# Optimization experiments

Hardware: AMD Instinct MI355X
Metric: run time of the kernel (lower is better)

Reference implementation:

```python
"""One inference step of a 2-layer hybrid decoder trunk (Hymba-style parallel head groups).

Each layer: h = RMSNorm(x); one combined input projection h @ w_in whose columns are split into
  * group A (Conformer convolution module, CONV_DIM channels): GLU -> causal depthwise conv (width 31)
    -> LayerNorm over channels (per token) -> swish
  * group B (RetNet multi-scale retention, RET_HEADS heads): rotary q/k, per-head decay gamma_h,
    chunkwise-recurrent retention, per-head GroupNorm, swish output gate
  outputs concatenated [A | B] -> one output projection w_out; residual add.
  Then h = RMSNorm(x); squared-ReLU MLP (4*D_MODEL); residual add. Final RMSNorm.

Inputs:
  x_prompt   (BATCH, SEQ, D_MODEL)            positions 0..SEQ-1, empty initial state
  x_sample   (DEC_BATCH, DEC_SEQ, D_MODEL)    positions PAST_LEN..PAST_LEN+DEC_SEQ-1
  cache_conv (DEPTH, DEC_BATCH, CONV_WIDTH-1, CONV_DIM)   last 30 GLU rows per layer
  state_ret  (DEPTH, DEC_BATCH, RET_HEADS, RET_HEAD_DIM, RET_HEAD_DIM)  retention state per layer
  weights stacked over DEPTH (final_norm_g: (D_MODEL,))
Returns the tuple:
  y_prompt            (BATCH, SEQ, D_MODEL)
  y_sample            (DEC_BATCH, DEC_SEQ, D_MODEL)
  new_conv_prompt     (DEPTH, BATCH, CONV_WIDTH-1, CONV_DIM)
  new_ret_prompt      (DEPTH, BATCH, RET_HEADS, RET_HEAD_DIM, RET_HEAD_DIM)
  new_conv_sample     (DEPTH, DEC_BATCH, CONV_WIDTH-1, CONV_DIM)
  new_ret_sample      (DEPTH, DEC_BATCH, RET_HEADS, RET_HEAD_DIM, RET_HEAD_DIM)
"""
import jax, jax.numpy as jnp
from jax import lax

D_MODEL = 1024
BATCH = 8
SEQ = 2048
DEPTH = 2
DEC_BATCH = 128
DEC_SEQ = 4
PAST_LEN = 16384

CONV_DIM = D_MODEL // 2
CONV_WIDTH = 31
RET_DIM = D_MODEL - CONV_DIM
RET_HEADS = 4
RET_HEAD_DIM = RET_DIM // RET_HEADS
RET_CHUNK = 128
D_FF = 4 * D_MODEL
ROPE_BASE = 10000.0
EPS = 1e-6
IN_COLS = 2 * CONV_DIM + 4 * RET_DIM


def rmsnorm(x, g):
    xf = x.astype(jnp.float32)
    y = xf * lax.rsqrt(jnp.mean(xf * xf, axis=-1, keepdims=True) + EPS)
    return (y * g.astype(jnp.float32)).astype(x.dtype)


def rotary(t, pos):
    half = t.shape[-1] // 2
    inv = ROPE_BASE ** (-jnp.arange(half, dtype=jnp.float32) / half)
    ang = pos[:, None] * inv[None, :]
    cos, sin = jnp.cos(ang), jnp.sin(ang)
    t1, t2 = t[..., :half], t[..., half:]
    return jnp.concatenate([t1 * cos - t2 * sin, t2 * cos + t1 * sin], axis=-1)


def retention_log_gamma():
    return jnp.log(1.0 - jnp.exp2(-5.0 - jnp.arange(RET_HEADS, dtype=jnp.float32)))


def retention_chunk(state, q, k, v, log_gamma):
    L = q.shape[2]
    idx = jnp.arange(L, dtype=jnp.float32)
    diff = idx[:, None] - idx[None, :]
    decay = jnp.where(diff[None] >= 0,
                      jnp.exp(log_gamma[:, None, None] * jnp.maximum(diff, 0.0)[None]), 0.0)
    scores = jnp.einsum('bhid,bhjd->bhij', q, k) * decay
    inner = jnp.einsum('bhij,bhjv->bhiv', scores, v)
    cross = jnp.einsum('bhid,bhdv->bhiv', q, state) * jnp.exp(log_gamma[:, None] * (idx + 1.0))[None, :, :, None]
    k_dec = k * jnp.exp(log_gamma[:, None] * (L - 1.0 - idx))[None, :, :, None]
    new_state = state * jnp.exp(log_gamma * L)[None, :, None, None] + jnp.einsum('bhjd,bhjv->bhdv', k_dec, v)
    return new_state, inner + cross


def retention(q, k, v, state):
    B, H, T, d = q.shape
    C = RET_CHUNK if T % RET_CHUNK == 0 else T
    n = T // C
    log_gamma = retention_log_gamma()

    def to_chunks(t):
        return t.reshape(B, H, n, C, t.shape[-1]).transpose(2, 0, 1, 3, 4)

    def step(s, qkv):
        return retention_chunk(s, qkv[0], qkv[1], qkv[2], log_gamma)

    final, outs = lax.scan(step, state, (to_chunks(q), to_chunks(k), to_chunks(v)))
    o = outs.transpose(1, 2, 0, 3, 4).reshape(B, H, T, v.shape[-1])
    return o, final


def mixer(h, conv_buf, ret_state, pos0, w_in, conv_w, conv_b, conv_ln_g, conv_ln_b, ret_gn_g, w_out):
    B, T, _ = h.shape
    proj = h @ w_in
    c0 = 2 * CONV_DIM
    a, b, q, k, v, g = jnp.split(proj, [CONV_DIM, c0, c0 + RET_DIM, c0 + 2 * RET_DIM, c0 + 3 * RET_DIM], axis=-1)

    glu = a * jax.nn.sigmoid(b)
    xp = jnp.concatenate([conv_buf.astype(glu.dtype), glu], axis=1)
    c = lax.conv_general_dilated(xp, conv_w[:, None, :].astype(xp.dtype), (1,), 'VALID',
                                 dimension_numbers=('NWC', 'WIO', 'NWC'),
                                 feature_group_count=CONV_DIM) + conv_b.astype(xp.dtype)
    new_buf = xp[:, -(CONV_WIDTH - 1):]
    cf = c.astype(jnp.float32)
    mu = jnp.mean(cf, axis=-1, keepdims=True)
    var = jnp.mean(jnp.square(cf - mu), axis=-1, keepdims=True)
    cn = (cf - mu) * lax.rsqrt(var + EPS) * conv_ln_g.astype(jnp.float32) + conv_ln_b.astype(jnp.float32)
    conv_out = jax.nn.silu(cn).astype(h.dtype)

    pos = pos0 + jnp.arange(T, dtype=jnp.float32)

    def heads(t):
        return t.reshape(B, T, RET_HEADS, RET_HEAD_DIM).transpose(0, 2, 1, 3).astype(jnp.float32)

    qh = rotary(heads(q), pos)
    kh = rotary(heads(k), pos) * (RET_HEAD_DIM ** -0.5)
    vh = heads(v)
    o, new_state = retention(qh, kh, vh, ret_state.astype(jnp.float32))
    omu = jnp.mean(o, axis=-1, keepdims=True)
    ovar = jnp.mean(jnp.square(o - omu), axis=-1, keepdims=True)
    on = ((o - omu) * lax.rsqrt(ovar + EPS)).transpose(0, 2, 1, 3).reshape(B, T, RET_DIM)
    ret_out = (on * ret_gn_g.astype(jnp.float32) * jax.nn.silu(g.astype(jnp.float32))).astype(h.dtype)

    y = jnp.concatenate([conv_out, ret_out], axis=-1) @ w_out
    return y, new_buf, new_state.astype(ret_state.dtype)


def trunk(x, conv_bufs, ret_states, pos0, norm1_g, w_in, conv_w, conv_b, conv_ln_g, conv_ln_b,
          ret_gn_g, w_out, norm2_g, w_up, w_down, final_norm_g):
    new_bufs, new_states = [], []
    for l in range(DEPTH):
        y, nb, ns = mixer(rmsnorm(x, norm1_g[l]), conv_bufs[l], ret_states[l], pos0, w_in[l], conv_w[l],
                          conv_b[l], conv_ln_g[l], conv_ln_b[l], ret_gn_g[l], w_out[l])
        x = x + y
        hf = rmsnorm(x, norm2_g[l]) @ w_up[l]
        x = x + jnp.square(jax.nn.relu(hf)) @ w_down[l]
        new_bufs.append(nb)
        new_states.append(ns)
    return rmsnorm(x, final_norm_g), jnp.stack(new_bufs), jnp.stack(new_states)


def setup_inputs(seed: int = 0) -> dict:
    key = jax.random.key(seed)
    ks = jax.random.split(key, 20)
    f32 = jnp.float32
    nrm = lambda k, s, sc: jax.random.normal(k, s, f32) * sc
    return {
        "x_prompt": nrm(ks[0], (BATCH, SEQ, D_MODEL), 1.0),
        "x_sample": nrm(ks[1], (DEC_BATCH, DEC_SEQ, D_MODEL), 1.0),
        "cache_conv": nrm(ks[2], (DEPTH, DEC_BATCH, CONV_WIDTH - 1, CONV_DIM), 0.5),
        "state_ret": nrm(ks[3], (DEPTH, DEC_BATCH, RET_HEADS, RET_HEAD_DIM, RET_HEAD_DIM), 0.5),
        "norm1_g": 1.0 + nrm(ks[4], (DEPTH, D_MODEL), 0.02),
        "w_in": nrm(ks[5], (DEPTH, D_MODEL, IN_COLS), D_MODEL ** -0.5),
        "conv_w": nrm(ks[6], (DEPTH, CONV_WIDTH, CONV_DIM), CONV_WIDTH ** -0.5),
        "conv_b": nrm(ks[7], (DEPTH, CONV_DIM), 0.02),
        "conv_ln_g": 1.0 + nrm(ks[8], (DEPTH, CONV_DIM), 0.02),
        "conv_ln_b": nrm(ks[9], (DEPTH, CONV_DIM), 0.02),
        "ret_gn_g": 1.0 + nrm(ks[10], (DEPTH, RET_DIM), 0.02),
        "w_out": nrm(ks[11], (DEPTH, D_MODEL, D_MODEL), D_MODEL ** -0.5),
        "norm2_g": 1.0 + nrm(ks[12], (DEPTH, D_MODEL), 0.02),
        "w_up": nrm(ks[13], (DEPTH, D_MODEL, D_FF), D_MODEL ** -0.5),
        "w_down": nrm(ks[14], (DEPTH, D_FF, D_MODEL), D_FF ** -0.5),
        "final_norm_g": 1.0 + nrm(ks[15], (D_MODEL,), 0.02),
    }


def reference(x_prompt, x_sample, cache_conv, state_ret, norm1_g, w_in, conv_w, conv_b, conv_ln_g,
              conv_ln_b, ret_gn_g, w_out, norm2_g, w_up, w_down, final_norm_g):
    conv0 = jnp.zeros((DEPTH, x_prompt.shape[0], CONV_WIDTH - 1, CONV_DIM), x_prompt.dtype)
    ret0 = jnp.zeros((DEPTH, x_prompt.shape[0], RET_HEADS, RET_HEAD_DIM, RET_HEAD_DIM), state_ret.dtype)
    y_prompt, new_conv_prompt, new_ret_prompt = trunk(
        x_prompt, conv0, ret0, 0.0, norm1_g, w_in, conv_w, conv_b, conv_ln_g, conv_ln_b,
        ret_gn_g, w_out, norm2_g, w_up, w_down, final_norm_g)
    y_sample, new_conv_sample, new_ret_sample = trunk(
        x_sample, cache_conv, state_ret, float(PAST_LEN), norm1_g, w_in, conv_w, conv_b, conv_ln_g,
        conv_ln_b, ret_gn_g, w_out, norm2_g, w_up, w_down, final_norm_g)
    return (y_prompt, y_sample, new_conv_prompt, new_ret_prompt, new_conv_sample, new_ret_sample)
```

## Files before the change

kernel.hip:

```cpp
#include <hip/hip_runtime.h>
#include <hip/hip_cooperative_groups.h>
#include <cstdio>
#include <cstdint>
namespace cg = cooperative_groups;
namespace pg8 {
#define PG8_LAS __attribute__((address_space(3)))
typedef unsigned short bf16_t;
typedef short bf16x8 __attribute__((ext_vector_type(8)));
typedef float f32x4 __attribute__((ext_vector_type(4)));
typedef unsigned u32x4 __attribute__((ext_vector_type(4)));
constexpr int BM = 256, BK = 64, HALF = 128, HTB = HALF * BK * 2  , STAGE_BYTES = 8 * HTB, NXCD = 8, WGM = 8;

__host__ __device__ __forceinline__ int lds_byte(int r, int c) { const int st = (r >> 4) * 2 + (c >> 5), rr = r & 15, cc = c & 31, ob = rr * 64 + cc * 2; return st * 1024 + (ob ^ (((ob >> 9) & 1) << 5)); }
__host__ __device__ __forceinline__ void stage_rc(int b, int& R, int& C) { const int st = b / 1024, sb = b % 1024, swz = sb ^ (((sb >> 9) & 1) << 5); R = (st >> 1) * 16 + swz / 64; C = (st & 1) * 32 + (swz % 64) / 2; }
__host__ __device__ __forceinline__ int perm32(int rho) { const int n = rho >> 4, i = rho & 15; return 8 * (i >> 2) + 4 * n + (i & 3); }

struct Unit { int pm, pn; };
struct Gemm { const bf16_t* A; const bf16_t* Bt; int M, N, K; };

struct StaticOrder {
    int nM, nN, nwg, G, c;
    __host__ __device__ void init(int M, int N, int G_, int c_) { nM = M / BM; nN = N / BM; nwg = nM * nN; G = G_; c = c_; }
    __host__ __device__ bool next(int i, Unit& u) const {
        const long L = (long)i * G + c; if (L >= nwg) return false;
// ... 127 lines not shown
}

#ifndef REP_P0
#define REP_P0 1
#endif
#ifndef REP_BIG
#define REP_BIG 1
#endif
#ifndef REP_SMALL
#define REP_SMALL 1
#endif
#ifndef REP_P2
#define REP_P2 1
#endif
#ifndef REP_P3
#define REP_P3 1
#endif
#define LAS __attribute__((address_space(3)))
typedef unsigned short bf16;
typedef float f32x4 __attribute__((ext_vector_type(4)));
typedef float f32x2 __attribute__((ext_vector_type(2)));
typedef unsigned u32x4 __attribute__((ext_vector_type(4)));
typedef unsigned u32x2 __attribute__((ext_vector_type(2)));
typedef short bf16x8 __attribute__((ext_vector_type(8)));
typedef short s16x4 __attribute__((ext_vector_type(4)));

constexpr int D = 1024, MP = 16384, MS = 512, M = MP + MS, SEQ = 2048, NIN = 3072, FF = 4096, CD = 512, NH = 4, HD = 128, CW = 31, NPOS = 2052;
constexpr float EPS = 1e-6f;
constexpr int NWAVES = 8, NTHREADS = 512;
constexpr int LDS_BYTES = 147456;
constexpr size_t MiB = 1u << 20;
constexpr size_t WS_CTL = 0, CTL_BYTES = 65536;
constexpr size_t WS_ROPE = 1 * MiB;
constexpr size_t WS_ZERO = 2 * MiB + 512 * 1024;
constexpr size_t WS_SSQ = 3 * MiB;
constexpr size_t WS_W = 4 * MiB, W_LAYER = 24 * MiB;
constexpr size_t W_IN = 0, W_OUT = 6 * MiB, W_UP = 8 * MiB, W_DN = 16 * MiB;
constexpr size_t WS_XN = 52 * MiB;
constexpr size_t WS_R1 = 85 * MiB;
constexpr size_t WS_H = WS_R1;
constexpr size_t ACT512 = (size_t)M * 512 * 2;
constexpr size_t WS_GLU = WS_R1, WS_Q = WS_GLU + ACT512, WS_K = WS_Q + ACT512, WS_V = WS_K + ACT512, WS_GATE = WS_V + ACT512;
constexpr size_t WS_MIX = WS_GATE + ACT512;
constexpr size_t WS_KV = WS_MIX + (size_t)M * 1024 * 2;
constexpr size_t WS_SB = WS_KV + 32 * MiB;
constexpr size_t WS_END = WS_SB + 16 * MiB;
static_assert(WS_END <= 256 * MiB, "ws map");
static_assert(WS_H + (size_t)M * FF * 2 <= WS_END, "ws map H");
constexpr size_t O_Y = 0, O_CP = (size_t)M * D, O_RP = O_CP + 2 * 8 * 30 * 512, O_CS = O_RP + 2 * 8 * 4 * 128 * 128, O_RS = O_CS + 2 * 128 * 30 * 512;

__device__ const float ROPE_INV[64] = {
1.0f, 0.865964353f, 0.749894202f, 0.649381638f, 0.562341332f, 0.486967534f, 0.421696514f, 0.365174115f, 0.316227764f, 0.273841977f, 0.237137377f, 0.2053525f, 0.177827939f, 0.153992653f, 0.133352146f, 0.115478195f, 0.100000001f, 0.0865964293f, 0.0749894232f, 0.0649381652f, 0.0562341325f, 0.0486967526f, 0.0421696492f, 0.0365174115f, 0.0316227749f, 0.0273841955f, 0.0237137377f, 0.0205352511f, 0.0177827943f, 0.0153992651f, 0.013335214f, 0.0115478197f, 0.00999999978f, 0.00865964312f, 0.00749894232f, 0.00649381615f, 0.00562341325f, 0.00486967526f, 0.00421696482f, 0.00365174119f, 0.00316227763f, 0.00273841969f, 0.00237137382f, 0.00205352507f, 0.00177827943f, 0.00153992651f, 0.00133352145f, 0.00115478202f, 0.00100000005f, 0.000865964335f, 0.000749894185f, 0.000649381604f, 0.000562341302f, 0.000486967532f, 0.000421696517f, 0.000365174114f, 0.000316227757f, 0.000273841957f, 0.00023713737f, 0.00020535251f, 0.00017782794f, 0.00015399266f, 0.00013335215f, 0.0001154782f
};

struct Args { const float* in[16]; float* out; unsigned char* ws; };

__device__ __forceinline__ float bf2f(unsigned short x) { return __uint_as_float(((unsigned)x) << 16); }
__device__ __forceinline__ float bflo(unsigned w) { return __uint_as_float(w << 16); }
__device__ __forceinline__ float bfhi(unsigned w) { return __uint_as_float(w & 0xffff0000u); }
typedef __bf16 bf16x2_t __attribute__((ext_vector_type(2)));
__device__ __forceinline__ unsigned pk_bf16(float lo, float hi) { const f32x2 v = {lo, hi}; return __builtin_bit_cast(unsigned, __builtin_convertvector(v, bf16x2_t)); }
__device__ __forceinline__ float wave_sum(float v) {
#pragma unroll
    for (int o = 1; o < 64; o <<= 1) v += __shfl_xor(v, o);
    return v;
}
__device__ __forceinline__ int ltid() { int t = threadIdx.x; asm volatile("" : "+v"(t)); return t; }
// ... 228 lines not shown
                        for (int fb = 0; fb < 4; ++fb) acc[fa][fb] = __builtin_amdgcn_mfma_f32_16x16x32_bf16(b[ks][fb], a[ks][fa], acc[fa][fb], 0, 0, 0);
            }
#undef SG_GLOAD_A
#undef SG_GLOAD_B
        }
        __syncthreads();
        LAS float* part = (LAS float*)lds + wave * (64 * SG_LD);
#pragma unroll
        for (int fa = 0; fa < 4; ++fa)
#pragma unroll
            for (int fb = 0; fb < 4; ++fb) *(LAS f32x4*)(part + (16 * fa + r) * SG_LD + 16 * fb + 4 * q) = acc[fa][fb];
        __syncthreads();
        if (RT == 1) {
            const int row = tid >> 3, s4 = (tid & 7) * 4;
            f32x4 va = (f32x4){0.f, 0.f, 0.f, 0.f}, vb = va;
#pragma unroll
            for (int w = 0; w < 8; ++w) { const LAS float* p = (const LAS float*)lds + w * (64 * SG_LD) + row * SG_LD + s4; va += *(const LAS f32x4*)p; vb += *(const LAS f32x4*)(p + 32); }
            E.small(rowbase + row, cg, s4, va, vb);
        } else {
            const int row = tid >> 2, rr = row & 63, hh = row >> 6;
#pragma unroll
            for (int j = 0; j < 2; ++j) {
                const int s4 = (tid & 3) * 4 + 16 * j;
                f32x4 va = (f32x4){0.f, 0.f, 0.f, 0.f}, vb = va;
#pragma unroll
                for (int w = 0; w < 4; ++w) { const LAS float* p = (const LAS float*)lds + (hh * 4 + w) * (64 * SG_LD) + rr * SG_LD + s4; va += *(const LAS f32x4*)p; vb += *(const LAS f32x4*)(p + 32); }
                E.small(rowbase + row, cg, s4, va, vb);
            }
        }
        __syncthreads();
    }
}

__device__ __forceinline__ int win_dest_row(int s) {
    if (s < 512) return ((s >> 7) << 8) + (s & 127);
    if (s < 1024) { const int t = s - 512; return ((t >> 7) << 8) + 128 + (t & 127); }
    if (s < 2048) { const int t = s - 1024; const int which = t >> 9, hd = (t >> 7) & 3, d = t & 127; return 1024 + which * 512 + (hd >> 1) * 256 + (d >> 6) * 128 + (hd & 1) * 64 + (d & 63); }
    return s;
}
__device__ __forceinline__ void p0_transpose_item(const float* W, const float* gk, int K, int N, bf16* WT, bool perm, LAS float* scr, int item, int lane) {
    const int nblk = N / 32, kb = item / nblk, nb = item % nblk, k0 = 64 * kb, n0 = 32 * nb;
#pragma unroll
    for (int i = 0; i < 32; ++i) { const int kk = 2 * i + (lane >> 5); const float gg = gk ? gk[k0 + kk] : 1.0f; scr[kk * 33 + (lane & 31)] = gg * __builtin_nontemporal_load(W + (size_t)(k0 + kk) * N + n0 + (lane & 31)); }
    asm volatile("s_waitcnt lgkmcnt(0)" ::: "memory");
    const int c = lane & 7;
    const int drow0 = perm ? win_dest_row(n0) : n0;
#pragma unroll
    for (int j = 0; j < 4; ++j) { const int n = (lane >> 3) + 8 * j; const LAS float* s = scr + (8 * c) * 33 + n;
        u32x4 o; o.x = pk_bf16(s[0 * 33], s[1 * 33]); o.y = pk_bf16(s[2 * 33], s[3 * 33]); o.z = pk_bf16(s[4 * 33], s[5 * 33]); o.w = pk_bf16(s[6 * 33], s[7 * 33]);
        *(u32x4*)(WT + (size_t)(drow0 + n) * K + k0 + 8 * c) = o; }
    asm volatile("s_waitcnt lgkmcnt(0)" ::: "memory");
}
__device__ __forceinline__ void sincos_acc(float ang, float& c, float& s) {
    const double a = (double)ang;
    const double kd = __builtin_rint(a * 0.63661977236758134308);
    double r = __builtin_fma(-kd, 1.57079632679489655800, a);
    r = __builtin_fma(-kd, 6.12323399573676603587e-17, r);
    const int n = ((int)kd) & 3;
    const double r2 = r * r;
    double sp = -1.0 / 1307674368000.0;
    sp = sp * r2 + 1.0 / 6227020800.0; sp = sp * r2 - 1.0 / 39916800.0; sp = sp * r2 + 1.0 / 362880.0; sp = sp * r2 - 1.0 / 5040.0; sp = sp * r2 + 1.0 / 120.0; sp = sp * r2 - 1.0 / 6.0; sp = sp * r2 + 1.0;
    const double sn = r * sp;
    double cp = 1.0 / 20922789888000.0;
    cp = cp * r2 - 1.0 / 87178291200.0; cp = cp * r2 + 1.0 / 479001600.0; cp = cp * r2 - 1.0 / 3628800.0; cp = cp * r2 + 1.0 / 40320.0; cp = cp * r2 - 1.0 / 720.0; cp = cp * r2 + 1.0 / 24.0; cp = cp * r2 - 0.5; cp = cp * r2 + 1.0;
    const double cs = cp;
    double so, co;
    if (n == 0) { so = sn; co = cs; } else if (n == 1) { so = cs; co = -sn; } else if (n == 2) { so = -sn; co = -cs; } else { so = -cs; co = sn; }
    c = (float)co; s = (float)so;
}

__device__ __forceinline__ void p0_prologue(const Args& a, LAS unsigned char* lds, int wave, int lane) {
    unsigned char* ws = a.ws;
    const int G = gridDim.x, gw = blockIdx.x * NWAVES + wave, NGW = G * NWAVES;
    const int gt = blockIdx.x * NTHREADS + threadIdx.x, NGT = G * NTHREADS;
    float* ssq = (float*)(ws + WS_SSQ);
    for (int i = gt; i < 4 * M; i += NGT) ssq[M + i] = 0.f;
    for (int i = gt; i < 30 * 512 / 2; i += NGT) ((unsigned*)(ws + WS_ZERO))[i] = 0u;
    f32x2* rope = (f32x2*)(ws + WS_ROPE);
    for (int i = gt; i < NPOS * 64; i += NGT) {
        const int p = i >> 6, dd = i & 63;
        const float pos = p < SEQ ? (float)p : (float)(16384 + (p - SEQ));
        const float ang = pos * ROPE_INV[dd];
        float c, s; sincos_acc(ang, c, s);
        rope[i] = (f32x2){c, s};
    }
    LAS float* scr = (LAS float*)(lds + wave * 16384);
    constexpr int I_IN = (D / 64) * (NIN / 32), I_O = (D / 64) * (D / 32), I_UP = (D / 64) * (FF / 32), I_DN = (FF / 64) * (D / 32), I_L = I_IN + I_O + I_UP + I_DN;
    for (int it = gw; it < 2 * I_L; it += NGW) {
        const int l = it / I_L; int r = it % I_L;
        unsigned char* wl = ws + WS_W + (size_t)l * W_LAYER;
        if (r < I_IN) { p0_transpose_item(a.in[5] + (size_t)l * D * NIN, a.in[4] + l * D, D, NIN, (bf16*)(wl + W_IN), true, scr, r, lane); continue; } r -= I_IN;
        if (r < I_O) { p0_transpose_item(a.in[11] + (size_t)l * D * D, nullptr, D, D, (bf16*)(wl + W_OUT), false, scr, r, lane); continue; } r -= I_O;
        if (r < I_UP) { p0_transpose_item(a.in[13] + (size_t)l * D * FF, a.in[12] + l * D, D, FF, (bf16*)(wl + W_UP), false, scr, r, lane); continue; } r -= I_UP;
        p0_transpose_item(a.in[14] + (size_t)l * FF * D, nullptr, FF, D, (bf16*)(wl + W_DN), false, scr, r, lane);
    }
    bf16* XN = (bf16*)(ws + WS_XN);
    for (int m = gw; m < M; m += 2 * NGW) {
        const int m2 = m + NGW; const bool has2 = m2 < M; const int mb = has2 ? m2 : m;
        const float* xa = m < MP ? a.in[0] + (size_t)m * D : a.in[1] + (size_t)(m - MP) * D;
        const float* xb = mb < MP ? a.in[0] + (size_t)mb * D : a.in[1] + (size_t)(mb - MP) * D;
        f32x4 va[4], vb[4];
#pragma unroll
        for (int j = 0; j < 4; ++j) { va[j] = __builtin_nontemporal_load((const f32x4*)(xa + 4 * lane + 256 * j)); vb[j] = __builtin_nontemporal_load((const f32x4*)(xb + 4 * lane + 256 * j)); }
        float sa = 0.f, sb = 0.f;
#pragma unroll
        for (int j = 0; j < 4; ++j) {
            sa += (va[j][0] * va[j][0] + va[j][1] * va[j][1]) + (va[j][2] * va[j][2] + va[j][3] * va[j][3]);
            sb += (vb[j][0] * vb[j][0] + vb[j][1] * vb[j][1]) + (vb[j][2] * vb[j][2] + vb[j][3] * vb[j][3]);
            u32x2 w; w.x = pk_bf16(va[j][0], va[j][1]); w.y = pk_bf16(va[j][2], va[j][3]);
            *(u32x2*)(XN + (size_t)m * D + 4 * lane + 256 * j) = w;
// ... 30 lines not shown
        float acc = bias;
#pragma unroll
        for (int k = 0; k < CW; ++k) acc += w[k] * in[t + k];
        co[t * 512 + c] = acc;
    }
    if (SAMPLE) {
#pragma unroll
        for (int jj = 0; jj < 30; ++jj) __builtin_nontemporal_store(in[jj + NT], out_conv + ((size_t)b * 30 + jj) * 512 + c);
    } else if (tt == SEQ / NT - 1) {
#pragma unroll
        for (int jj = 0; jj < 30; ++jj) __builtin_nontemporal_store(in[jj + NT], out_conv + ((size_t)b * 30 + jj) * 512 + c);
    }
    __syncthreads();
    for (int t = wave; t < NT; t += NWAVES) {
        const size_t row = SAMPLE ? (size_t)MP + 4 * b + t : (size_t)b * SEQ + t0 + t;
        f32x4 v0 = *(const LAS f32x4*)(co + t * 512 + lane * 8), v1 = *(const LAS f32x4*)(co + t * 512 + lane * 8 + 4);
        float s = (v0[0] + v0[1]) + (v0[2] + v0[3]) + (v1[0] + v1[1]) + (v1[2] + v1[3]);
        s = wave_sum(s);
        const float mean = s * (1.0f / 512.0f);
        v0 = v0 - mean; v1 = v1 - mean;
        float q = (v0[0] * v0[0] + v0[1] * v0[1]) + (v0[2] * v0[2] + v0[3] * v0[3]) + (v1[0] * v1[0] + v1[1] * v1[1]) + (v1[2] * v1[2] + v1[3] * v1[3]);
        q = wave_sum(q);
        const float rstd = rsqrtf(q * (1.0f / 512.0f) + EPS);
        const f32x4 g0 = *(const f32x4*)(lng + lane * 8), g1 = *(const f32x4*)(lng + lane * 8 + 4), b0 = *(const f32x4*)(lnb + lane * 8), b1 = *(const f32x4*)(lnb + lane * 8 + 4);
        f32x4 y0 = v0 * rstd * g0 + b0, y1 = v1 * rstd * g1 + b1;
#pragma unroll
        for (int e = 0; e < 4; ++e) { y0[e] = y0[e] * sigmoidf_(y0[e]); y1[e] = y1[e] * sigmoidf_(y1[e]); }
        u32x4 o; o.x = pk_bf16(y0[0], y0[1]); o.y = pk_bf16(y0[2], y0[3]); o.z = pk_bf16(y1[0], y1[1]); o.w = pk_bf16(y1[2], y1[3]);
        *(u32x4*)(mix + row * D + lane * 8) = o;
    }
    __syncthreads();
}

__device__ __forceinline__ void conv_pair(LAS unsigned char* lds, int pr, const bf16* glu, const bf16* zrows, const float* cw, const float* cb, const float* lng, const float* lnb, bf16* mix, float* out_conv) {
    const int tid = ltid(), lane = tid & 63, half = __builtin_amdgcn_readfirstlane(tid >> 8), wl = __builtin_amdgcn_readfirstlane((tid >> 6) & 3), t = tid & 255;
    const int itc = pr * 2 + half, b = itc >> 6, tt = itc & 63, t0 = tt * 32;
    constexpr int NT = 32, NI = NT + 30;
    const bf16* halo = tt > 0 ? glu + ((size_t)b * SEQ + t0 - 30) * 512 : zrows;
    f32x2 in2[NI];
#pragma unroll
    for (int j = 0; j < NI; ++j) {
        const unsigned w = j < 30 ? *(const unsigned*)(halo + (size_t)j * 512 + 2 * t) : *(const unsigned*)(glu + ((size_t)b * SEQ + t0 + (j - 30)) * 512 + 2 * t);
        in2[j] = (f32x2){bflo(w), bfhi(w)};
    }
    f32x2 w2[CW];
#pragma unroll
    for (int k = 0; k < CW; ++k) w2[k] = *(const f32x2*)(cw + k * 512 + 2 * t);
    const f32x2 bias2 = *(const f32x2*)(cb + 2 * t);
    LAS float* co = (LAS float*)(lds + half * 65536);
#pragma unroll
    for (int u = 0; u < NT; ++u) {
        f32x2 acc = bias2;
#pragma unroll
        for (int k = 0; k < CW; ++k) acc = w2[k] * in2[u + k] + acc;
        *(LAS f32x2*)(co + u * 512 + 2 * t) = acc;
    }
    if (tt == SEQ / NT - 1) {
#pragma unroll
        for (int jj = 0; jj < 30; ++jj) __builtin_nontemporal_store(in2[jj + NT], (f32x2*)(out_conv + ((size_t)b * 30 + jj) * 512 + 2 * t));
    }
    const f32x4 g0 = *(const f32x4*)(lng + lane * 8), g1 = *(const f32x4*)(lng + lane * 8 + 4), b0 = *(const f32x4*)(lnb + lane * 8), b1 = *(const f32x4*)(lnb + lane * 8 + 4);
    __syncthreads();
    for (int u = wl; u < NT; u += 4) {
        const size_t row = (size_t)b * SEQ + t0 + u;
        f32x4 v0 = *(const LAS f32x4*)(co + u * 512 + lane * 8), v1 = *(const LAS f32x4*)(co + u * 512 + lane * 8 + 4);
        float sm = (v0[0] + v0[1]) + (v0[2] + v0[3]) + (v1[0] + v1[1]) + (v1[2] + v1[3]);
        sm = wave_sum(sm);
        const float mean = sm * (1.0f / 512.0f);
        v0 = v0 - mean; v1 = v1 - mean;
        float qv = (v0[0] * v0[0] + v0[1] * v0[1]) + (v0[2] * v0[2] + v0[3] * v0[3]) + (v1[0] * v1[0] + v1[1] * v1[1]) + (v1[2] * v1[2] + v1[3] * v1[3]);
        qv = wave_sum(qv);
        const float rstd = rsqrtf(qv * (1.0f / 512.0f) + EPS);
        f32x4 y0 = v0 * rstd * g0 + b0, y1 = v1 * rstd * g1 + b1;
#pragma unroll
        for (int e = 0; e < 4; ++e) { y0[e] = y0[e] * sigmoidf_(y0[e]); y1[e] = y1[e] * sigmoidf_(y1[e]); }
// ... 60 lines not shown
        kv = scale_bf16x8(kv, exp2f(lg2 * (float)(127 - j)));
        *(LAS u32x4*)(Kt + j * TS + cc * 16) = kv; *(LAS u32x4*)(Vt + j * TS + cc * 16) = vv;
    }
    __syncthreads();
    const int r = lane & 15, q = lane >> 4;
    f32x4 acc[2][8];
#pragma unroll
    for (int u = 0; u < 2; ++u)
#pragma unroll
        for (int vf = 0; vf < 8; ++vf) acc[u][vf] = (f32x4){0.f, 0.f, 0.f, 0.f};
#pragma unroll
    for (int ks = 0; ks < 4; ++ks) {
        const bf16x8 b0 = tr_frag(Kt, 32 * ks + 8 * q, 32 * ks + 8 * q + 4, 32 * wl, lane);
        const bf16x8 b1 = tr_frag(Kt, 32 * ks + 8 * q, 32 * ks + 8 * q + 4, 32 * wl + 16, lane);
#pragma unroll
        for (int vf = 0; vf < 8; ++vf) {
            const bf16x8 afrag = tr_frag(Vt, 32 * ks + 8 * q, 32 * ks + 8 * q + 4, 16 * vf, lane);
            acc[0][vf] = __builtin_amdgcn_mfma_f32_16x16x32_bf16(afrag, b0, acc[0][vf], 0, 0, 0);
            acc[1][vf] = __builtin_amdgcn_mfma_f32_16x16x32_bf16(afrag, b1, acc[1][vf], 0, 0, 0);
        }
    }
    bf16* dst = kvbuf + ((size_t)((b * NH + h) * 16 + c)) * 16384 + (size_t)(32 * wl + r) * 128 + 4 * q;
#pragma unroll
    for (int u = 0; u < 2; ++u)
#pragma unroll
        for (int vf = 0; vf < 8; ++vf) { u32x2 w; w.x = pk_bf16(acc[u][vf][0], acc[u][vf][1]); w.y = pk_bf16(acc[u][vf][2], acc[u][vf][3]); *(u32x2*)(dst + (size_t)u * 16 * 128 + 16 * vf) = w; }
    __syncthreads();
}

__device__ __forceinline__ void retout_item(LAS unsigned char* lds, int b, int h, int c, const bf16* Q, const bf16* K, const bf16* V, const bf16* GATE, const bf16* sb, bf16* mix,
                                            float lg2, int wave, int lane) {
    LAS unsigned char* Kt = lds; LAS unsigned char* Vt = lds + 128 * TS; LAS unsigned char* St = lds + 256 * TS;
    const int tid = ltid(); lane = tid & 63; wave = __builtin_amdgcn_readfirstlane(tid >> 6); const size_t r0 = (size_t)b * SEQ + c * 128;
    {
        u32x4 kv[4], vv[4], sv[4];
        const bf16* sp = sb + ((size_t)((b * NH + h) * 16 + (c > 0 ? c : 1))) * 16384;
#pragma unroll
        for (int i = 0; i < 4; ++i) {
            const int chunk = tid + 512 * i, j = chunk >> 4, cc = chunk & 15;
            kv[i] = *(const u32x4*)(K + (r0 + j) * 512 + h * 128 + cc * 8);
            vv[i] = *(const u32x4*)(V + (r0 + j) * 512 + h * 128 + cc * 8);
            sv[i] = *(const u32x4*)(sp + j * 128 + cc * 8);
        }
#pragma unroll
        for (int i = 0; i < 4; ++i) {
            const int chunk = tid + 512 * i, j = chunk >> 4, cc = chunk & 15;
            *(LAS u32x4*)(Kt + j * TS + cc * 16) = kv[i]; *(LAS u32x4*)(Vt + j * TS + cc * 16) = vv[i]; *(LAS u32x4*)(St + j * TS + cc * 16) = sv[i];
        }
    }
    __syncthreads();
    const int r = lane & 15, q = lane >> 4;
    const size_t rowi = r0 + 16 * wave + r;
    bf16x8 qf[4];
#pragma unroll
    for (int ks = 0; ks < 4; ++ks) qf[ks] = *(const bf16x8*)(Q + rowi * 512 + h * 128 + 32 * ks + 8 * q);
    f32x4 sc[8];
#pragma unroll
    for (int jf = 0; jf < 8; ++jf) {
        sc[jf] = (f32x4){0.f, 0.f, 0.f, 0.f};
        if (jf <= wave) {
#pragma unroll
            for (int ks = 0; ks < 4; ++ks) {
                const bf16x8 kf = *(const LAS bf16x8*)(Kt + (16 * jf + r) * TS + (32 * ks + 8 * q) * 2);
                sc[jf] = __builtin_amdgcn_mfma_f32_16x16x32_bf16(kf, qf[ks], sc[jf], 0, 0, 0);
            }
#pragma unroll
            for (int e = 0; e < 4; ++e) { const int dlt = (16 * wave + r) - (16 * jf + 4 * q + e); sc[jf][e] = dlt >= 0 ? sc[jf][e] * exp2f(lg2 * (float)dlt) : 0.f; }
        }
    }
    f32x4 ao[8], ac[8];
#pragma unroll
    for (int vf = 0; vf < 8; ++vf) { ao[vf] = (f32x4){0.f, 0.f, 0.f, 0.f}; ac[vf] = (f32x4){0.f, 0.f, 0.f, 0.f}; }
#pragma unroll
    for (int k2 = 0; k2 < 4; ++k2) {
        if (2 * k2 <= wave) {
            union { u32x4 u; bf16x8 v; } pf;
            pf.u.x = pk_bf16(sc[2 * k2][0], sc[2 * k2][1]); pf.u.y = pk_bf16(sc[2 * k2][2], sc[2 * k2][3]); pf.u.z = pk_bf16(sc[2 * k2 + 1][0], sc[2 * k2 + 1][1]); pf.u.w = pk_bf16(sc[2 * k2 + 1][2], sc[2 * k2 + 1][3]);
#pragma unroll
            for (int vf = 0; vf < 8; ++vf) {
                const bf16x8 af = tr_frag(Vt, 32 * k2 + 4 * q, 32 * k2 + 16 + 4 * q, 16 * vf, lane);
// ... 75 lines not shown
        *(f32x4*)(sout + (size_t)d * 128 + v4) = ns;
    }
    *(LAS f32x4*)(red + (dg * 4 + 0) * 128 + v4) = p0; *(LAS f32x4*)(red + (dg * 4 + 1) * 128 + v4) = p1; *(LAS f32x4*)(red + (dg * 4 + 2) * 128 + v4) = p2; *(LAS f32x4*)(red + (dg * 4 + 3) * 128 + v4) = p3;
    __syncthreads();
    const int i = tid >> 7, v = tid & 127;
    float cross = 0.f;
#pragma unroll
    for (int g = 0; g < 16; ++g) cross += red[(g * 4 + i) * 128 + v];
    float o = exp2f(lg2 * (float)(i + 1)) * cross;
#pragma unroll
    for (int j = 0; j < 4; ++j) o += scs[i * 4 + j] * vs[j * 128 + v];
    float s = wave_sum(o);
    if (lane == 0) wsum[wave] = s;
    __syncthreads();
    const float mean = (wsum[2 * i] + wsum[2 * i + 1]) * (1.0f / 128.0f);
    const float dv = o - mean;
    float qv = wave_sum(dv * dv);
    if (lane == 0) wsum[8 + wave] = qv;
    __syncthreads();
    const float rstd = rsqrtf((wsum[8 + 2 * i] + wsum[8 + 2 * i + 1]) * (1.0f / 128.0f) + EPS);
    const float gt = bf2f(GATE[(row0 + i) * 512 + h * 128 + v]);
    const unsigned pk = pk_bf16(dv * rstd * gt, 0.f);
    mix[(row0 + i) * D + 512 + h * 128 + v] = (bf16)(pk & 0xffffu);
    __syncthreads();
}

__device__ __forceinline__ void ret_sample_pair(LAS unsigned char* lds, int pair, const bf16* Q, const bf16* K, const bf16* V, const bf16* GATE, const float* state_in, float* out_state, bf16* mix) {
    const int tid = ltid(), half = __builtin_amdgcn_readfirstlane(tid >> 8), t = tid & 255, lane = tid & 63, wl = __builtin_amdgcn_readfirstlane((tid >> 6) & 3);
    const int item = pair * 2 + half, b = item >> 2, h = item & 3;
    const float lg2 = __log2f(1.0f - exp2f(-5.0f - (float)h));
    LAS float* base = (LAS float*)(lds + half * 32768);
    LAS float* qs = base; LAS float* ks = base + 512; LAS float* vs = base + 1024; LAS float* red = base + 2048;
    const size_t row0 = (size_t)MP + 4 * b;
    unsigned short rq[2], rk[2], rv[2];
#pragma unroll
    for (int u = 0; u < 2; ++u) { const int e = t + 256 * u, i = e >> 7, d = e & 127; const size_t o = (row0 + i) * 512 + h * 128 + d; rq[u] = Q[o]; rk[u] = K[o]; rv[u] = V[o]; }
    asm volatile("" : "+v"(rq[0]), "+v"(rq[1]), "+v"(rk[0]), "+v"(rk[1]), "+v"(rv[0]), "+v"(rv[1]));
#pragma unroll
    for (int u = 0; u < 2; ++u) { const int e = t + 256 * u; qs[e] = bf2f(rq[u]); ks[e] = bf2f(rk[u]); vs[e] = bf2f(rv[u]); }
    const float gt0 = bf2f(GATE[(row0 + wl) * 512 + h * 128 + lane]), gt1 = bf2f(GATE[(row0 + wl) * 512 + h * 128 + 64 + lane]);
    __syncthreads();
    {
        const int v4 = (t & 31) * 4, dg = t >> 5;
        const float g4 = exp2f(lg2 * 4.0f), gk0 = exp2f(lg2 * 3.0f), gk1 = exp2f(lg2 * 2.0f), gk2 = exp2f(lg2);
        const float* sin_ = state_in + ((size_t)(b * NH + h) * 128) * 128; float* sout = out_state + ((size_t)(b * NH + h) * 128) * 128;
        const f32x4 vv0 = *(const LAS f32x4*)(vs + v4), vv1 = *(const LAS f32x4*)(vs + 128 + v4), vv2 = *(const LAS f32x4*)(vs + 256 + v4), vv3 = *(const LAS f32x4*)(vs + 384 + v4);
        f32x4 p0 = (f32x4){0.f, 0.f, 0.f, 0.f}, p1 = p0, p2 = p0, p3 = p0;
        f32x4 s4[16];
#pragma unroll
        for (int dd = 0; dd < 16; ++dd) s4[dd] = __builtin_nontemporal_load((const f32x4*)(sin_ + (size_t)(dg * 16 + dd) * 128 + v4));
#pragma unroll
        for (int dd = 0; dd < 16; ++dd) {
            const int d = dg * 16 + dd;
            p0 += s4[dd] * qs[d]; p1 += s4[dd] * qs[128 + d]; p2 += s4[dd] * qs[256 + d]; p3 += s4[dd] * qs[384 + d];
            const f32x4 ns = s4[dd] * g4 + vv0 * (gk0 * ks[d]) + vv1 * (gk1 * ks[128 + d]) + vv2 * (gk2 * ks[256 + d]) + vv3 * ks[384 + d];
            __builtin_nontemporal_store(ns, (f32x4*)(sout + (size_t)d * 128 + v4));
        }
        *(LAS f32x4*)(red + (dg * 4 + 0) * 128 + v4) = p0; *(LAS f32x4*)(red + (dg * 4 + 1) * 128 + v4) = p1; *(LAS f32x4*)(red + (dg * 4 + 2) * 128 + v4) = p2; *(LAS f32x4*)(red + (dg * 4 + 3) * 128 + v4) = p3;
    }
    __syncthreads();
    {
        const int i = wl;
        float o0 = 0.f, o1 = 0.f;
#pragma unroll
        for (int g = 0; g < 8; ++g) { o0 += red[(g * 4 + i) * 128 + lane]; o1 += red[(g * 4 + i) * 128 + 64 + lane]; }
        const float gi = exp2f(lg2 * (float)(i + 1));
        o0 *= gi; o1 *= gi;
#pragma unroll
        for (int j = 0; j < 4; ++j) {
            if (j <= i) {
                float p = qs[i * 128 + lane] * ks[j * 128 + lane] + qs[i * 128 + 64 + lane] * ks[j * 128 + 64 + lane];
                p = wave_sum(p) * exp2f(lg2 * (float)(i - j));
// ... 94 lines not shown
    bf16* KVB = (bf16*)(ws + WS_KV);
    bf16* SB = (bf16*)(ws + WS_SB);
    float* XR = a.out + O_Y;
    volatile LAS unsigned* MISC = (volatile LAS unsigned*)(lds + LDS_BYTES - 256);
    if (tid < 64) MISC[tid] = 0u;
    __syncthreads();
    XcdBarrier bar = xcd_barrier_post((unsigned*)(ws + WS_CTL) + 4096, MISC + 8);

#ifndef SKIP_P0
    for (int rep = 0; rep < REP_P0; ++rep) p0_prologue(a, lds, wave, lane);
#endif
    if (a.ws == nullptr) grid.sync();
    GRID_SYNC();

    for (int l = 0; l < 2; ++l) {
        const unsigned char* wl = ws + WS_W + (size_t)l * W_LAYER;
        {
            pg8::Gemm g{XN, (const bf16*)(wl + W_IN), MP, NIN, D}; pg8::StaticOrder S; S.init(MP, NIN, G, bid);
            EpiIn E{ssq + (size_t)(2 * l) * M, GLU, Qb, Kb, Vb, GATE, rope, a.in[10] + l * 512};
#ifndef SKIP_IN
            for (int rep = 0; rep < REP_BIG; ++rep) pg8::gemm_phase<EpiIn, pg8::StaticOrder, true, true>(lds, g, S, E);
#endif
            for (int rep = 0; rep < REP_SMALL; ++rep) small_gemm<EpiIn, 2>(lds, XN, (const bf16*)(wl + W_IN), D, 48, E);
        }
        GRID_SYNC();
        {
            const float* cw = a.in[6] + (size_t)l * CW * 512; const float* cb = a.in[7] + l * 512; const float* lng = a.in[8] + l * 512; const float* lnb = a.in[9] + l * 512;
            const float* cache = a.in[2] + (size_t)l * 128 * 30 * 512;
            float* ocp = a.out + O_CP + (size_t)l * 8 * 30 * 512; float* ocs = a.out + O_CS + (size_t)l * 128 * 30 * 512;
            const float* st_in = a.in[3] + (size_t)l * 128 * NH * 16384; float* ors = a.out + O_RS + (size_t)l * 128 * NH * 16384;
            for (int rep = 0; rep < REP_P2; ++rep)
            for (int it = bid; it < 896; it += G) {
#ifndef SKIP_P2
                if (it < 256) { conv_pair(lds, it, GLU, (const bf16*)(ws + WS_ZERO), cw, cb, lng, lnb, MIX, ocp); }
                else if (it < 384) { conv_item<4, true>(lds, it - 256, 0, GLU, cache, cw, cb, lng, lnb, MIX, ocs, wave, lane); }
                else if (it < 640) { kvloc_pair(lds, it - 384, Kb, Vb, KVB); }
                else { ret_sample_pair(lds, it - 640, Qb, Kb, Vb, GATE, st_in, ors, MIX); }
#endif
            }
        }
        GRID_SYNC();
        scan_phase(KVB, SB, a.out + O_RP + (size_t)l * 8 * NH * 16384);
        GRID_SYNC();
        {
#ifndef SKIP_P3
            for (int rep = 0; rep < REP_P3; ++rep)
            for (int it = bid; it < 512; it += G) { const int h = (it >> 4) & 3; retout_item(lds, it >> 6, h, it & 15, Qb, Kb, Vb, GATE, SB, MIX, __log2f(1.0f - exp2f(-5.0f - (float)h)), wave, lane); }
#endif
        }
        GRID_SYNC();
        {
            pg8::Gemm g{MIX, (const bf16*)(wl + W_OUT), MP, D, D}; pg8::StaticOrder S; S.init(MP, D, G, bid);
            EpiRes E{XN, ssq + (size_t)(2 * l + 1) * M};
#ifndef SKIP_RES
            pg8::gemm_phase<EpiRes, pg8::StaticOrder, true, true>(lds, g, S, E);
#endif
            small_gemm<EpiRes, 1>(lds, MIX, (const bf16*)(wl + W_OUT), D, 16, E);
        }
        GRID_SYNC();
        {
            pg8::Gemm g{XN, (const bf16*)(wl + W_UP), MP, FF, D}; pg8::StaticOrder S; S.init(MP, FF, G, bid);
            EpiUp E{ssq + (size_t)(2 * l + 1) * M, Hb};
#ifndef SKIP_UP
            for (int rep = 0; rep < REP_BIG; ++rep) pg8::gemm_phase<EpiUp, pg8::StaticOrder, true, true>(lds, g, S, E);
#endif
            for (int rep = 0; rep < REP_SMALL; ++rep) small_gemm<EpiUp, 2>(lds, XN, (const bf16*)(wl + W_UP), D, 64, E);
        }
        GRID_SYNC();
        {
            pg8::Gemm g{Hb, (const bf16*)(wl + W_DN), MP, D, FF}; pg8::StaticOrder S; S.init(MP, D, G, bid);
            EpiRes E{XN, ssq + (size_t)(2 * l + 2) * M};
#ifndef SKIP_RES
            pg8::gemm_phase<EpiRes, pg8::StaticOrder, true, true>(lds, g, S, E);
#endif
            small_gemm<EpiRes, 1>(lds, Hb, (const bf16*)(wl + W_DN), FF, 16, E);
        }
        GRID_SYNC();
    }
    {
        const float* gf = a.in[15]; const float* sq = ssq + (size_t)4 * M;
        const int gw = bid * NWAVES + wave, NGW = G * NWAVES;
        for (int m0 = gw; m0 < M; m0 += 4 * NGW) {
            u32x4 v[4][2]; float rs[4];
#pragma unroll
            for (int u = 0; u < 4; ++u) {
                const int m = (m0 + u * NGW) < M ? (m0 + u * NGW) : m0;
                rs[u] = sq[m];
                v[u][0] = *(const u32x4*)(XN + (size_t)m * D + 8 * lane); v[u][1] = *(const u32x4*)(XN + (size_t)m * D + 8 * lane + 512);
            }
#pragma unroll
            for (int u = 0; u < 4; ++u) {
                const int m = m0 + u * NGW;
                if (m < M) {
                    const float rstd = rsqrtf(rs[u] * (1.0f / D) + EPS);
                    float* yrow = XR + (size_t)m * D;
#pragma unroll
                    for (int j = 0; j < 2; ++j) {
                        const u32x4 w = v[u][j];
                        const f32x4 g0 = *(const f32x4*)(gf + 8 * lane + 512 * j), g1 = *(const f32x4*)(gf + 8 * lane + 512 * j + 4);
                        f32x4 y0, y1;
                        y0[0] = bflo(w.x) * rstd * g0[0]; y0[1] = bfhi(w.x) * rstd * g0[1]; y0[2] = bflo(w.y) * rstd * g0[2]; y0[3] = bfhi(w.y) * rstd * g0[3];
                        y1[0] = bflo(w.z) * rstd * g1[0]; y1[1] = bfhi(w.z) * rstd * g1[1]; y1[2] = bflo(w.w) * rstd * g1[2]; y1[3] = bfhi(w.w) * rstd * g1[3];
                        __builtin_nontemporal_store(y0, (f32x4*)(yrow + 8 * lane + 512 * j)); __builtin_nontemporal_store(y1, (f32x4*)(yrow + 8 * lane + 512 * j + 4));
                    }
                }
            }
        }
    }
// ... 24 lines not shown
```

Baseline: 1.081 ms.

## Add split-K 32-column small GEMM for decode residual projections; drop zero-halo buffer

Adds a dedicated small GEMM for the 512 decode rows of the out-projection and down-projection. It uses 64x32 tiles with 256 work items, an 8-way split-K across waves, double-buffered register prefetch, an LDS reduction and a fused residual/sum-of-squares epilogue. This replaces the generic small_gemm path, aiming for more parallelism on the residual-producing decode GEMMs. It also removes the zeroed halo buffer in favour of predicated loads in the conv path, skips loading the unused state tile for chunk 0 in retout, and simplifies the ret_sample loads. These side changes add little and may change instruction scheduling.

Measured after the change: 1.077 ms. No clear change (-0.4%).

```diff
diff --git a/kernel.hip b/kernel.hip
--- a/kernel.hip
+++ b/kernel.hip
@@ -183,7 +183,6 @@
 constexpr size_t MiB = 1u << 20;
 constexpr size_t WS_CTL = 0, CTL_BYTES = 65536;
 constexpr size_t WS_ROPE = 1 * MiB;
-constexpr size_t WS_ZERO = 2 * MiB + 512 * 1024;
 constexpr size_t WS_SSQ = 3 * MiB;
 constexpr size_t WS_W = 4 * MiB, W_LAYER = 24 * MiB;
 constexpr size_t W_IN = 0, W_OUT = 6 * MiB, W_UP = 8 * MiB, W_DN = 16 * MiB;
@@ -478,6 +477,69 @@
     }
 }
 
+__device__ __forceinline__ void small_gemm32(LAS unsigned char* lds, const bf16* A, const bf16* Bt, int K, const EpiRes& E) {
+    const int tid = ltid(), lane = tid & 63, wave = __builtin_amdgcn_readfirstlane(tid >> 6), r = lane & 15, q = lane >> 4;
+    const int kw = K >> 3;
+    for (int it = blockIdx.x; it < 256; it += gridDim.x) {
+        const int rt = it >> 5, cg = it & 31;
+        const int rowbase = MP + 64 * rt;
+        f32x4 acc[4][2];
+#pragma unroll
+        for (int i = 0; i < 4; ++i) { acc[i][0] = (f32x4){0.f, 0.f, 0.f, 0.f}; acc[i][1] = (f32x4){0.f, 0.f, 0.f, 0.f}; }
+        {
+            LAS unsigned char* st = lds + wave * 9216;
+            const int lrow = lane >> 3, lch = lane & 7;
+            const bf16* ag = A + (size_t)(rowbase + lrow) * K + wave * kw + lch * 8;
+            const bf16* bg = Bt + (size_t)(32 * cg + lrow) * K + wave * kw + lch * 8;
+            const int wro = lrow * 144 + lch * 16, fro = r * 144 + q * 16;
+            u32x4 ga0[8], gb0[4], ga1[8], gb1[4];
+#define SG_GLOAD(ga, gb, kk) do { _Pragma("unroll") for (int i = 0; i < 8; ++i) ga[i] = *(const u32x4*)(ag + (size_t)(8 * i) * K + (kk)); \
+            _Pragma("unroll") for (int i = 0; i < 4; ++i) gb[i] = *(const u32x4*)(bg + (size_t)(8 * i) * K + (kk)); } while (0)
+#define SG_STEP(ga, gb, knext) do { bf16x8 a[2][4], b[2][2]; \
+            _Pragma("unroll") for (int i = 0; i < 8; ++i) *(LAS u32x4*)(st + i * (8 * 144) + wro) = ga[i]; \
+            _Pragma("unroll") for (int ks = 0; ks < 2; ++ks) _Pragma("unroll") for (int fa = 0; fa < 4; ++fa) a[ks][fa] = *(const LAS bf16x8*)(st + fa * (16 * 144) + fro + ks * 64); \
+            asm volatile("s_waitcnt lgkmcnt(0)" ::: "memory"); \
+            _Pragma("unroll") for (int i = 0; i < 4; ++i) *(LAS u32x4*)(st + i * (8 * 144) + wro) = gb[i]; \
+            _Pragma("unroll") for (int ks = 0; ks < 2; ++ks) _Pragma("unroll") for (int fb = 0; fb < 2; ++fb) b[ks][fb] = *(const LAS bf16x8*)(st + fb * (16 * 144) + fro + ks * 64); \
+            asm volatile("s_waitcnt lgkmcnt(0)" ::: "memory"); \
+            if ((knext) < kw) SG_GLOAD(ga, gb, (knext)); \
+            _Pragma("unroll") for (int ks = 0; ks < 2; ++ks) _Pragma("unroll") for (int fa = 0; fa < 4; ++fa) _Pragma("unroll") for (int fb = 0; fb < 2; ++fb) \
+                acc[fa][fb] = __builtin_amdgcn_mfma_f32_16x16x32_bf16(b[ks][fb], a[ks][fa], acc[fa][fb], 0, 0, 0); } while (0)
+            SG_GLOAD(ga0, gb0, 0); SG_GLOAD(ga1, gb1, 64);
+#pragma unroll 1
+            for (int kk = 0; kk < kw; kk += 128) {
+                SG_STEP(ga0, gb0, kk + 128);
+                SG_STEP(ga1, gb1, kk + 192);
+            }
+#undef SG_GLOAD
+#undef SG_STEP
+        }
+        __syncthreads();
+        LAS float* part = (LAS float*)lds + wave * (64 * 36);
+#pragma unroll
+        for (int fa = 0; fa < 4; ++fa)
+#pragma unroll
+            for (int fb = 0; fb < 2; ++fb) *(LAS f32x4*)(part + (16 * fa + r) * 36 + 16 * fb + 4 * q) = acc[fa][fb];
+        __syncthreads();
+        const int row = tid >> 3, s4 = (tid & 7) * 4;
+        f32x4 va = (f32x4){0.f, 0.f, 0.f, 0.f};
+#pragma unroll
+        for (int w = 0; w < 8; ++w) va += *(const LAS f32x4*)((const LAS float*)lds + w * (64 * 36) + row * 36 + s4);
+        {
+            const int grow = rowbase + row;
+            bf16* p = E.xs + (size_t)grow * D + 32 * cg + s4;
+            const u32x2 r0 = *(const u32x2*)p;
+            const float x0 = bflo(r0.x) + va[0], x1 = bfhi(r0.x) + va[1], x2 = bflo(r0.y) + va[2], x3 = bfhi(r0.y) + va[3];
+            float ss = (x0 * x0 + x1 * x1) + (x2 * x2 + x3 * x3);
+            u32x2 w0; w0.x = pk_bf16(x0, x1); w0.y = pk_bf16(x2, x3);
+            *(u32x2*)p = w0;
+            ss += __shfl_xor(ss, 1); ss += __shfl_xor(ss, 2); ss += __shfl_xor(ss, 4);
+            if ((tid & 7) == 0) unsafeAtomicAdd(E.ssq + grow, ss);
+        }
+        __syncthreads();
+    }
+}
+
 __device__ __forceinline__ int win_dest_row(int s) {
     if (s < 512) return ((s >> 7) << 8) + (s & 127);
     if (s < 1024) { const int t = s - 512; return ((t >> 7) << 8) + 128 + (t & 127); }
@@ -521,7 +583,6 @@
     const int gt = blockIdx.x * NTHREADS + threadIdx.x, NGT = G * NTHREADS;
     float* ssq = (float*)(ws + WS_SSQ);
     for (int i = gt; i < 4 * M; i += NGT) ssq[M + i] = 0.f;
-    for (int i = gt; i < 30 * 512 / 2; i += NGT) ((unsigned*)(ws + WS_ZERO))[i] = 0u;
     f32x2* rope = (f32x2*)(ws + WS_ROPE);
     for (int i = gt; i < NPOS * 64; i += NGT) {
         const int p = i >> 6, dd = i & 63;
@@ -618,15 +679,16 @@
     __syncthreads();
 }
 
-__device__ __forceinline__ void conv_pair(LAS unsigned char* lds, int pr, const bf16* glu, const bf16* zrows, const float* cw, const float* cb, const float* lng, const float* lnb, bf16* mix, float* out_conv) {
+__device__ __forceinline__ void conv_pair(LAS unsigned char* lds, int pr, const bf16* glu, const float* cw, const float* cb, const float* lng, const float* lnb, bf16* mix, float* out_conv) {
     const int tid = ltid(), lane = tid & 63, half = __builtin_amdgcn_readfirstlane(tid >> 8), wl = __builtin_amdgcn_readfirstlane((tid >> 6) & 3), t = tid & 255;
     const int itc = pr * 2 + half, b = itc >> 6, tt = itc & 63, t0 = tt * 32;
     constexpr int NT = 32, NI = NT + 30;
-    const bf16* halo = tt > 0 ? glu + ((size_t)b * SEQ + t0 - 30) * 512 : zrows;
     f32x2 in2[NI];
 #pragma unroll
     for (int j = 0; j < NI; ++j) {
-        const unsigned w = j < 30 ? *(const unsigned*)(halo + (size_t)j * 512 + 2 * t) : *(const unsigned*)(glu + ((size_t)b * SEQ + t0 + (j - 30)) * 512 + 2 * t);
+        const int tk = t0 - 30 + j;
+        unsigned w = 0u;
+        if (tk >= 0) w = *(const unsigned*)(glu + ((size_t)b * SEQ + tk) * 512 + 2 * t);
         in2[j] = (f32x2){bflo(w), bfhi(w)};
     }
     f32x2 w2[CW];
@@ -753,20 +815,19 @@
                                             float lg2, int wave, int lane) {
     LAS unsigned char* Kt = lds; LAS unsigned char* Vt = lds + 128 * TS; LAS unsigned char* St = lds + 256 * TS;
     const int tid = ltid(); lane = tid & 63; wave = __builtin_amdgcn_readfirstlane(tid >> 6); const size_t r0 = (size_t)b * SEQ + c * 128;
-    {
-        u32x4 kv[4], vv[4], sv[4];
-        const bf16* sp = sb + ((size_t)((b * NH + h) * 16 + (c > 0 ? c : 1))) * 16384;
+#pragma unroll
+    for (int i = 0; i < 4; ++i) {
+        const int chunk = tid + 512 * i, j = chunk >> 4, cc = chunk & 15;
+        const u32x4 kv = *(const u32x4*)(K + (r0 + j) * 512 + h * 128 + cc * 8);
+        const u32x4 vv = *(const u32x4*)(V + (r0 + j) * 512 + h * 128 + cc * 8);
+        *(LAS u32x4*)(Kt + j * TS + cc * 16) = kv; *(LAS u32x4*)(Vt + j * TS + cc * 16) = vv;
+    }
+    if (c > 0) {
+        const bf16* sp = sb + ((size_t)((b * NH + h) * 16 + c)) * 16384;
 #pragma unroll
         for (int i = 0; i < 4; ++i) {
             const int chunk = tid + 512 * i, j = chunk >> 4, cc = chunk & 15;
-            kv[i] = *(const u32x4*)(K + (r0 + j) * 512 + h * 128 + cc * 8);
-            vv[i] = *(const u32x4*)(V + (r0 + j) * 512 + h * 128 + cc * 8);
-            sv[i] = *(const u32x4*)(sp + j * 128 + cc * 8);
-        }
-#pragma unroll
-        for (int i = 0; i < 4; ++i) {
-            const int chunk = tid + 512 * i, j = chunk >> 4, cc = chunk & 15;
-            *(LAS u32x4*)(Kt + j * TS + cc * 16) = kv[i]; *(LAS u32x4*)(Vt + j * TS + cc * 16) = vv[i]; *(LAS u32x4*)(St + j * TS + cc * 16) = sv[i];
+            *(LAS u32x4*)(St + j * TS + cc * 16) = *(const u32x4*)(sp + j * 128 + cc * 8);
         }
     }
     __syncthreads();
@@ -908,12 +969,8 @@
     LAS float* base = (LAS float*)(lds + half * 32768);
     LAS float* qs = base; LAS float* ks = base + 512; LAS float* vs = base + 1024; LAS float* red = base + 2048;
     const size_t row0 = (size_t)MP + 4 * b;
-    unsigned short rq[2], rk[2], rv[2];
-#pragma unroll
-    for (int u = 0; u < 2; ++u) { const int e = t + 256 * u, i = e >> 7, d = e & 127; const size_t o = (row0 + i) * 512 + h * 128 + d; rq[u] = Q[o]; rk[u] = K[o]; rv[u] = V[o]; }
-    asm volatile("" : "+v"(rq[0]), "+v"(rq[1]), "+v"(rk[0]), "+v"(rk[1]), "+v"(rv[0]), "+v"(rv[1]));
-#pragma unroll
-    for (int u = 0; u < 2; ++u) { const int e = t + 256 * u; qs[e] = bf2f(rq[u]); ks[e] = bf2f(rk[u]); vs[e] = bf2f(rv[u]); }
+#pragma unroll
+    for (int u = 0; u < 2; ++u) { const int e = t + 256 * u, i = e >> 7, d = e & 127; const size_t o = (row0 + i) * 512 + h * 128 + d; qs[e] = bf2f(Q[o]); ks[e] = bf2f(K[o]); vs[e] = bf2f(V[o]); }
     const float gt0 = bf2f(GATE[(row0 + wl) * 512 + h * 128 + lane]), gt1 = bf2f(GATE[(row0 + wl) * 512 + h * 128 + 64 + lane]);
     __syncthreads();
     {
@@ -1074,7 +1131,7 @@
             for (int rep = 0; rep < REP_P2; ++rep)
             for (int it = bid; it < 896; it += G) {
 #ifndef SKIP_P2
-                if (it < 256) { conv_pair(lds, it, GLU, (const bf16*)(ws + WS_ZERO), cw, cb, lng, lnb, MIX, ocp); }
+                if (it < 256) { conv_pair(lds, it, GLU, cw, cb, lng, lnb, MIX, ocp); }
                 else if (it < 384) { conv_item<4, true>(lds, it - 256, 0, GLU, cache, cw, cb, lng, lnb, MIX, ocs, wave, lane); }
                 else if (it < 640) { kvloc_pair(lds, it - 384, Kb, Vb, KVB); }
                 else { ret_sample_pair(lds, it - 640, Qb, Kb, Vb, GATE, st_in, ors, MIX); }
@@ -1097,7 +1154,7 @@
 #ifndef SKIP_RES
             pg8::gemm_phase<EpiRes, pg8::StaticOrder, true, true>(lds, g, S, E);
 #endif
-            small_gemm<EpiRes, 1>(lds, MIX, (const bf16*)(wl + W_OUT), D, 16, E);
+            small_gemm32(lds, MIX, (const bf16*)(wl + W_OUT), D, E);
         }
         GRID_SYNC();
         {
@@ -1115,7 +1172,7 @@
 #ifndef SKIP_RES
             pg8::gemm_phase<EpiRes, pg8::StaticOrder, true, true>(lds, g, S, E);
 #endif
-            small_gemm<EpiRes, 1>(lds, Hb, (const bf16*)(wl + W_DN), FF, 16, E);
+            small_gemm32(lds, Hb, (const bf16*)(wl + W_DN), FF, E);
         }
         GRID_SYNC();
     }
```
